# Kernel optimization log

Hardware: AMD Instinct MI355X
Metric: run time of the kernel (lower is better)

The kernel has to match this reference:

```python
"""Hybrid bidirectional encoder trunk: DEPTH interleaved layers, applied with the same weights to two request groups.

Layer l uses token mixer (l mod 2): even layers use dilated sliding-window attention (LongNet-style
mixture of dilations, denominator-weighted merge), odd layers use banded windowed grouped-query attention
with a learned per-head sink logit. Each mixer branch is widened Mamba-block style with a SiLU gate path.
Both use ALiBi. Every layer is adaLN-modulated by a per-sequence conditioning vector and post-normalised
with DeepNorm residual scaling: x <- LN(alpha*x + gate*mixer(x*(1+scale)+shift)).

Inputs : x_prompt (BATCH, SEQ, D_MODEL), x_sample (DEC_BATCH, DEC_SEQ, D_MODEL),
         c_prompt (BATCH, D_MODEL), c_sample (DEC_BATCH, D_MODEL), per-layer weights.
Outputs: (y_prompt (BATCH, SEQ, D_MODEL), y_sample (DEC_BATCH, DEC_SEQ, D_MODEL)).
"""
import jax, jax.numpy as jnp
from jax import lax
import numpy as np

D_MODEL = 1024
BATCH = 4
SEQ = 8192
DEPTH = 4
DEC_BATCH = 8
DEC_SEQ = 4096

N_MIXERS = 2
HEAD_DIM = 64
E_MIX = D_MODEL
A_GROUPS = ((128, 1), (512, 4), (2048, 16))
N_GROUPS_A = len(A_GROUPS)
H_A = E_MIX // HEAD_DIM
BLK_A = 64
QKV_A = 3 * N_GROUPS_A * E_MIX
IN_A = QKV_A + E_MIX
H_B = E_MIX // HEAD_DIM
KV_B = 4
REP_B = H_B // KV_B
WIN_B = 128
BLK_B = 128
DQ_B = H_B * HEAD_DIM
DKV_B = KV_B * HEAD_DIM
IN_B = DQ_B + 2 * DKV_B + E_MIX
N_LAYERS_A = (DEPTH + 1) // 2
N_LAYERS_B = DEPTH // 2
DEEPNORM_ALPHA = (2.0 * DEPTH) ** 0.25
DEEPNORM_BETA = (8.0 * DEPTH) ** -0.25
LN_EPS = 1e-5


def _alibi_slopes(n):
    return jnp.asarray(2.0 ** (-8.0 * np.arange(1, n + 1) / n), dtype=jnp.float32)


def _layernorm(h, g, b):
    h32 = h.astype(jnp.float32)
    mu = jnp.mean(h32, axis=-1, keepdims=True)
    var = jnp.mean(jnp.square(h32 - mu), axis=-1, keepdims=True)
    return ((h32 - mu) * lax.rsqrt(var + LN_EPS) * g.astype(jnp.float32) + b.astype(jnp.float32)).astype(h.dtype)


def _dilated_group(q, k, v, dil, n_side, slopes):
    """q,k,v: (B,S,H,Dh). Query t attends to t + dil*j, |j| <= n_side. Returns out (B,S,H,Dh) f32, lse (B,S,H)."""
    B, S, H, Dh = q.shape
    L = S // dil
    nb = -(-L // BLK_A)
    Lp = nb * BLK_A

    def to_res(t):
        t = t.reshape(B, L, dil, H, Dh).transpose(0, 2, 1, 3, 4)
        return jnp.pad(t, ((0, 0), (0, 0), (0, Lp - L), (0, 0), (0, 0)))

    def band(t):
        t = jnp.pad(t, ((0, 0), (0, 0), (BLK_A, BLK_A), (0, 0), (0, 0))).reshape(B, dil, nb + 2, BLK_A, H, Dh)
        return jnp.concatenate([t[:, :, :-2], t[:, :, 1:-1], t[:, :, 2:]], axis=3)

    qb = to_res(q).reshape(B, dil, nb, BLK_A, H, Dh)
    kb = band(to_res(k))
    vb = band(to_res(v))
    s = jnp.einsum('bgnqhd,bgnkhd->bgnhqk', qb, kb, preferred_element_type=jnp.float32) * (Dh ** -0.5)
    i = jnp.arange(BLK_A)[:, None]
    j = jnp.arange(3 * BLK_A)[None, :]
    rel = j - BLK_A - i
    kpos = jnp.arange(nb)[:, None, None] * BLK_A + (j - BLK_A)[None]
    valid = (jnp.abs(rel) <= n_side)[None] & (kpos >= 0) & (kpos < L)
    bias = -slopes[:, None, None] * (dil * jnp.abs(rel)).astype(jnp.float32)[None]
    s = jnp.where(valid[:, None], s + bias, -jnp.inf)
    m = jnp.max(s, axis=-1, keepdims=True)
    p = jnp.exp(s - m)
    den = jnp.sum(p, axis=-1, keepdims=True)
    o = jnp.einsum('bgnhqk,bgnkhd->bgnqhd', p / den, vb.astype(jnp.float32))
    lse = (m + jnp.log(den))[..., 0]
    o = o.reshape(B, dil, Lp, H, Dh)[:, :, :L].transpose(0, 2, 1, 3, 4).reshape(B, S, H, Dh)
    lse = lse.transpose(0, 1, 2, 4, 3).reshape(B, dil, Lp, H)[:, :, :L].transpose(0, 2, 1, 3).reshape(B, S, H)
    return o, lse


def _mixer_a(u, w_in, w_out):
    B, S, _ = u.shape
    proj = u @ w_in
    qkv = proj[..., :QKV_A].reshape(B, S, N_GROUPS_A, 3, H_A, HEAD_DIM)
    z = proj[..., QKV_A:]
    slopes = _alibi_slopes(H_A)
    outs, lses = [], []
    for g, (win, dil) in enumerate(A_GROUPS):
        o, l = _dilated_group(qkv[:, :, g, 0], qkv[:, :, g, 1], qkv[:, :, g, 2], dil, win // (2 * dil), slopes)
        outs.append(o)
        lses.append(l)
    wts = jax.nn.softmax(jnp.stack(lses), axis=0)[..., None]
    att = jnp.sum(wts * jnp.stack(outs), axis=0).reshape(B, S, E_MIX).astype(u.dtype)
    return (att * jax.nn.silu(z)) @ w_out


def _mixer_b(u, w_in, w_out, sink):
    B, S, _ = u.shape
    nb = S // BLK_B
    proj = u @ w_in
    q = proj[..., :DQ_B].reshape(B, nb, BLK_B, KV_B, REP_B, HEAD_DIM)
    k = proj[..., DQ_B:DQ_B + DKV_B].reshape(B, S, KV_B, HEAD_DIM)
    v = proj[..., DQ_B + DKV_B:DQ_B + 2 * DKV_B].reshape(B, S, KV_B, HEAD_DIM)
    z = proj[..., DQ_B + 2 * DKV_B:]

    def band(t):
        t = jnp.pad(t, ((0, 0), (BLK_B, BLK_B), (0, 0), (0, 0))).reshape(B, nb + 2, BLK_B, KV_B, HEAD_DIM)
        return jnp.concatenate([t[:, :-2], t[:, 1:-1], t[:, 2:]], axis=2)

    kb, vb = band(k), band(v)
    s = jnp.einsum('bnqgrd,bnkgd->bngrqk', q, kb, preferred_element_type=jnp.float32) * (HEAD_DIM ** -0.5)
    i = jnp.arange(BLK_B)[:, None]
    j = jnp.arange(3 * BLK_B)[None, :]
    rel = j - BLK_B - i
    kpos = jnp.arange(nb)[:, None, None] * BLK_B + (j - BLK_B)[None]
    valid = (jnp.abs(rel) <= WIN_B)[None] & (kpos >= 0) & (kpos < S)
    slopes = _alibi_slopes(H_B).reshape(KV_B, REP_B)
    bias = -slopes[:, :, None, None] * jnp.abs(rel).astype(jnp.float32)
    s = jnp.where(valid[:, None, None], s + bias, -jnp.inf)
    snk = sink.astype(jnp.float32).reshape(KV_B, REP_B)[:, :, None, None]
    m = jnp.maximum(jnp.max(s, axis=-1, keepdims=True), snk)
    p = jnp.exp(s - m)
    den = jnp.sum(p, axis=-1, keepdims=True) + jnp.exp(snk - m)
    o = jnp.einsum('bngrqk,bnkgd->bnqgrd', p / den, vb.astype(jnp.float32))
    o = o.reshape(B, S, E_MIX).astype(u.dtype)
    return (o * jax.nn.silu(z)) @ w_out


def _trunk(x, c, w_mod, b_mod, ln_g, ln_b, w_in_a, w_out_a, w_in_b, w_out_b, sink_b):
    for l in range(DEPTH):
        mod = jax.nn.silu(c) @ w_mod[l] + b_mod[l]
        shift, scale, gate = jnp.split(mod[:, None, :], 3, axis=-1)
        u = x * (1 + scale) + shift
        if l % N_MIXERS == 0:
            y = _mixer_a(u, w_in_a[l // N_MIXERS], w_out_a[l // N_MIXERS])
        else:
            y = _mixer_b(u, w_in_b[l // N_MIXERS], w_out_b[l // N_MIXERS], sink_b[l // N_MIXERS])
        x = _layernorm(DEEPNORM_ALPHA * x + gate * y, ln_g[l], ln_b[l])
    return x


def setup_inputs(seed: int = 0) -> dict:
    key = jax.random.key(seed)
    ks = jax.random.split(key, 15)
    f32 = jnp.float32
    d_sc = D_MODEL ** -0.5
    e_sc = E_MIX ** -0.5
    return {
        "x_prompt": jax.random.normal(ks[0], (BATCH, SEQ, D_MODEL), f32),
        "x_sample": jax.random.normal(ks[1], (DEC_BATCH, DEC_SEQ, D_MODEL), f32),
        "c_prompt": jax.random.normal(ks[2], (BATCH, D_MODEL), f32),
        "c_sample": jax.random.normal(ks[3], (DEC_BATCH, D_MODEL), f32),
        "w_mod": jax.random.normal(ks[4], (DEPTH, D_MODEL, 3 * D_MODEL), f32) * (0.5 * d_sc),
        "b_mod": jax.random.normal(ks[5], (DEPTH, 3 * D_MODEL), f32) * 0.01,
        "ln_g": 1.0 + 0.02 * jax.random.normal(ks[6], (DEPTH, D_MODEL), f32),
        "ln_b": 0.02 * jax.random.normal(ks[7], (DEPTH, D_MODEL), f32),
        "w_in_a": jax.random.normal(ks[8], (N_LAYERS_A, D_MODEL, IN_A), f32) * d_sc,
        "w_out_a": jax.random.normal(ks[9], (N_LAYERS_A, E_MIX, D_MODEL), f32) * (e_sc * DEEPNORM_BETA),
        "w_in_b": jax.random.normal(ks[10], (N_LAYERS_B, D_MODEL, IN_B), f32) * d_sc,
        "w_out_b": jax.random.normal(ks[11], (N_LAYERS_B, E_MIX, D_MODEL), f32) * (e_sc * DEEPNORM_BETA),
        "sink_b": jax.random.normal(ks[12], (N_LAYERS_B, H_B), f32),
    }


def reference(x_prompt, x_sample, c_prompt, c_sample, w_mod, b_mod, ln_g, ln_b,
              w_in_a, w_out_a, w_in_b, w_out_b, sink_b):
    y_prompt = _trunk(x_prompt, c_prompt, w_mod, b_mod, ln_g, ln_b, w_in_a, w_out_a, w_in_b, w_out_b, sink_b)
    y_sample = _trunk(x_sample, c_sample, w_mod, b_mod, ln_g, ln_b, w_in_a, w_out_a, w_in_b, w_out_b, sink_b)
    return (y_prompt, y_sample)
```

## Files before the change

kernel.hip:

```cpp
#include <hip/hip_runtime.h>
#include <hip/hip_cooperative_groups.h>
#include <cstdio>
#include <cstdint>
namespace cg = cooperative_groups;
namespace pg8 {
#define PG8_LAS __attribute__((address_space(3)))
typedef unsigned short bf16_t;
typedef short bf16x8 __attribute__((ext_vector_type(8)));
typedef float f32x4 __attribute__((ext_vector_type(4)));
typedef unsigned u32x4 __attribute__((ext_vector_type(4)));
constexpr int BM = 256, BK = 64, HALF = 128, HTB = HALF * BK * 2  , STAGE_BYTES = 8 * HTB, NXCD = 8, WGM = 8;

__host__ __device__ __forceinline__ int lds_byte(int r, int c) { const int st = (r >> 4) * 2 + (c >> 5), rr = r & 15, cc = c & 31, ob = rr * 64 + cc * 2; return st * 1024 + (ob ^ (((ob >> 9) & 1) << 5)); }
__host__ __device__ __forceinline__ void stage_rc(int b, int& R, int& C) { const int st = b / 1024, sb = b % 1024, swz = sb ^ (((sb >> 9) & 1) << 5); R = (st >> 1) * 16 + swz / 64; C = (st & 1) * 32 + (swz % 64) / 2; }
__host__ __device__ __forceinline__ int perm32(int rho) { const int n = rho >> 4, i = rho & 15; return 8 * (i >> 2) + 4 * n + (i & 3); }

struct Unit { int pm, pn; };
struct Gemm { const bf16_t* A; const bf16_t* Bt; int M, N, K; };

struct StaticOrder {
    int nM, nN, nwg, G, c;
    __host__ __device__ void init(int M, int N, int G_, int c_) { nM = M / BM; nN = N / BM; nwg = nM * nN; G = G_; c = c_; }
    __host__ __device__ bool next(int i, Unit& u) const {
        const long L = (long)i * G + c; if (L >= nwg) return false;
        int wgid = (int)L; { const int q = nwg / NXCD, r = nwg % NXCD, xcd = wgid % NXCD, off = wgid / NXCD; wgid = (xcd < r ? xcd * (q + 1) : r * (q + 1) + (xcd - r) * q) + off; }
        const int nig = WGM * nN, gid = wgid / nig, fm = gid * WGM, gsz = (nM - fm) < WGM ? (nM - fm) : WGM;
        u.pm = fm + ((wgid % nig) % gsz); u.pn = (wgid % nig) / gsz; return true;
    }
    __device__ __forceinline__ void a_ready(const Unit&) const {}
    __device__ __forceinline__ void done(const Unit&) const {}
};

__device__ __forceinline__ unsigned cvt_pk_bf16(float lo, float hi) { unsigned r; asm volatile("v_cvt_pk_bf16_f32 %0, %1, %2" : "=v"(r) : "v"(lo), "v"(hi)); return r; }
typedef float f32x2 __attribute__((ext_vector_type(2)));
__device__ __forceinline__ f32x2 gelu_pk(f32x2 v) {
    const f32x2 av = __builtin_elementwise_abs(v), d = av * 0.2316418882f + 1.0f;
    f32x2 t; t.x = __builtin_amdgcn_rcpf(d.x); t.y = __builtin_amdgcn_rcpf(d.y);
    f32x2 q = t * 0.5307027145f + (-0.7265760135f); q = q * t + 0.7107068705f; q = q * t + (-0.142248368f); q = q * t + 0.127414796f; q = q * t;
    const f32x2 s = (v * v) * (-0.72134752044f);
    f32x2 e; e.x = __builtin_amdgcn_exp2f(s.x); e.y = __builtin_amdgcn_exp2f(s.y);
    const f32x2 m = v * (q * e), r = v - m;
    f32x2 o; o.x = v.x < 0.f ? m.x : r.x; o.y = v.y < 0.f ? m.y : r.y; return o;
}

template <int ACT  > struct EpiBf16 {
    static constexpr bool PERM = true, AFTER_DRAIN = false; static_assert(ACT == 0 || ACT == 1, "EpiBf16: ACT is 0 (none) or 1 (gelu_pk)");
    bf16_t* O; int ldc; const float* bias; int split_cols; size_t split_stride; float scale0;
    __device__ __forceinline__ void operator()(const f32x4 (&acc)[2][2][4][2], const Unit& u, int wr, int wc, int fr, int fq) const {
        const int row0 = u.pm * BM + wr * 64 + fr; int colt = u.pn * BM; bf16_t* base = O;
        float sc = 1.f; if (split_cols) { const int t = colt / split_cols; base += (size_t)t * split_stride; colt -= t * split_cols; if (t == 0) sc = scale0; }
        const int col0 = colt + wc * 32 + 8 * fq, bcol0 = u.pn * BM + wc * 32 + 8 * fq;
        f32x4 bv[2][2];
#pragma unroll
        for (int bj = 0; bj < 2; ++bj)
#pragma unroll
            for (int n = 0; n < 2; ++n) bv[bj][n] = bias ? *(const f32x4*)(bias + bcol0 + bj * HALF + 4 * n) : (f32x4){0.f, 0.f, 0.f, 0.f};
#pragma unroll
        for (int ai = 0; ai < 2; ++ai)
#pragma unroll
            for (int m = 0; m < 4; ++m) { bf16_t* rowp = base + (size_t)(row0 + ai * HALF + m * 16) * ldc + col0;
#pragma unroll
                for (int bj = 0; bj < 2; ++bj) { f32x4 v0 = acc[ai][bj][m][0] + bv[bj][0], v1 = acc[ai][bj][m][1] + bv[bj][1];
                    if (ACT == 1) { f32x2 a = gelu_pk((f32x2){v0[0], v0[1]}), b = gelu_pk((f32x2){v0[2], v0[3]}), c = gelu_pk((f32x2){v1[0], v1[1]}), d = gelu_pk((f32x2){v1[2], v1[3]});
                        v0 = (f32x4){a.x, a.y, b.x, b.y}; v1 = (f32x4){c.x, c.y, d.x, d.y}; }
                    v0 = v0 * sc; v1 = v1 * sc; u32x4 w; w.x = cvt_pk_bf16(v0[0], v0[1]); w.y = cvt_pk_bf16(v0[2], v0[3]); w.z = cvt_pk_bf16(v1[0], v1[1]); w.w = cvt_pk_bf16(v1[2], v1[3]);
                    *(u32x4*)(rowp + bj * HALF) = w; } }
    }
};
struct EpiRes {
    static constexpr bool PERM = false, AFTER_DRAIN = false;
    const float* xa; const float* xb; float* out; const float* gate_base; float alpha;
    __device__ __forceinline__ void operator()(const f32x4 (&acc)[2][2][4][2], const Unit& u, int wr, int wc, int fr, int fq) const {
        const int rowt = u.pm * BM;
        const int b = rowt < 32768 ? (rowt >> 13) : 4 + ((rowt - 32768) >> 12);
        const float* xs = rowt < 32768 ? xa + (size_t)rowt * 1024 : xb + (size_t)(rowt - 32768) * 1024;
        float* os = out + (size_t)rowt * 1024;
        const float* gp = gate_base + b * 3072;
        const int col0 = u.pn * BM + wc * 32 + 4 * fq;
        f32x4 gv[2][2];
#pragma unroll
        for (int bj = 0; bj < 2; ++bj)
#pragma unroll
            for (int n = 0; n < 2; ++n) gv[bj][n] = *(const f32x4*)(gp + col0 + bj * HALF + n * 16);
#pragma unroll
        for (int ai = 0; ai < 2; ++ai)
#pragma unroll
            for (int m = 0; m < 4; ++m) { const size_t off = (size_t)(wr * 64 + fr + ai * HALF + m * 16) * 1024 + col0;
#pragma unroll
                for (int bj = 0; bj < 2; ++bj)
#pragma unroll
                    for (int n = 0; n < 2; ++n) { const f32x4 xv = *(const f32x4*)(xs + off + bj * HALF + n * 16);
                        *(f32x4*)(os + off + bj * HALF + n * 16) = xv * alpha + gv[bj][n] * acc[ai][bj][m][n]; } }
    }
};
template <class Epi, class Sched, bool ALIGN_EPI = false, bool SP2 = false>
__device__ __forceinline__ void gemm_phase(PG8_LAS unsigned char* lds, const Gemm g, const Sched& S, const Epi& E) {
    int tid_l = threadIdx.x; asm volatile("" : "+v"(tid_l));
    const int tid = tid_l, wid = __builtin_amdgcn_readfirstlane(tid >> 6), lane = tid & 63, wr = wid >> 2, wc = wid & 3, fr = lane & 15, fq = lane >> 4;
    const int K = g.K, nt = K / BK;
    unsigned voffA[2], voffB[2];
#pragma unroll
    for (int i = 0; i < 2; ++i) { int R, C; stage_rc(tid * 16 + i * 8192, R, C); const int Rb = Epi::PERM ? ((R & ~31) + perm32(R & 31)) : R;
        voffA[i] = (unsigned)(R * K + C) * 2u; voffB[i] = (unsigned)(Rb * K + C) * 2u; }
    const size_t kstep = (size_t)(BK * 2);
    const size_t hstep = (size_t)HALF * K * 2;
    const size_t tstep = 2 * hstep;
    const unsigned ldsw = (unsigned)wid * 1024u;
    const int aoff = lds_byte(wr * 64 + fr, fq * 8), boff = lds_byte(wc * 32 + fr, fq * 8);
#define PG8_SA(b, h) (((b) * 2 + (h)) * HTB)
#define PG8_SB(b, h) ((4 + (b) * 2 + (h)) * HTB)
#define PG8_STAGE(bufoff, gbase, voff) do { _Pragma("unroll") for (int _i = 0; _i < 2; ++_i) \
        __builtin_amdgcn_global_load_lds((const unsigned*)((const char*)(gbase) + (voff)[_i]), (PG8_LAS unsigned*)(lds + (bufoff) + ldsw + _i * 8192), 16, 0, 0); } while (0)
#define PG8_LDA(dst, b, h) do { _Pragma("unroll") for (int m = 0; m < 4; ++m) _Pragma("unroll") for (int k = 0; k < 2; ++k) dst[m][k] = *(const PG8_LAS bf16x8*)(lds + PG8_SA(b, h) + aoff + m * 2048 + k * 1024); } while (0)
#define PG8_LDB(dst, b, h) do { _Pragma("unroll") for (int n = 0; n < 2; ++n) _Pragma("unroll") for (int k = 0; k < 2; ++k) dst[n][k] = *(const PG8_LAS bf16x8*)(lds + PG8_SB(b, h) + boff + n * 2048 + k * 1024); } while (0)
#define PG8_MMA(ai, bj, At, Bt) do { __builtin_amdgcn_s_setprio(1); _Pragma("unroll") for (int m = 0; m < 4; ++m) _Pragma("unroll") for (int n = 0; n < 2; ++n) _Pragma("unroll") for (int k = 0; k < 2; ++k) \
        acc[ai][bj][m][n] = __builtin_amdgcn_mfma_f32_16x16x32_bf16(Bt[n][k], At[m][k], acc[ai][bj][m][n], 0, 0, 0); __builtin_amdgcn_s_setprio(0); } while (0)
#define PG8_WAIT_V(n) asm volatile("s_waitcnt vmcnt(" #n ")" ::: "memory")
#define PG8_WAIT_L(n) asm volatile("s_waitcnt lgkmcnt(" #n ")" ::: "memory")
#define PG8_BAR __builtin_amdgcn_s_barrier()
#define PG8_SCHED __builtin_amdgcn_sched_barrier(0)
    Unit cur, nxt; int ui = 0;
    if (!S.next(0, cur)) return;
    f32x4 acc[2][2][4][2];
#pragma unroll
    for (int a = 0; a < 2; ++a)
#pragma unroll
        for (int b = 0; b < 2; ++b)
#pragma unroll
            for (int m = 0; m < 4; ++m)
#pragma unroll
                for (int n = 0; n < 2; ++n) acc[a][b][m][n] = (f32x4){0.f, 0.f, 0.f, 0.f};
    bf16x8 At[4][2], B0[2][2], B1[2][2];
    const char* cA = (const char*)g.A + (size_t)cur.pm * tstep; const char* cB = (const char*)g.Bt + (size_t)cur.pn * tstep;
    S.a_ready(cur);
    if constexpr (SP2) {
        PG8_STAGE(PG8_SB(0, 0), cB, voffB); PG8_STAGE(PG8_SB(0, 1), cB + hstep, voffB); PG8_STAGE(PG8_SA(0, 0), cA, voffA); PG8_STAGE(PG8_SA(0, 1), cA + hstep, voffA);
        if (wr == 1) PG8_BAR;
        PG8_WAIT_V(2); PG8_BAR;
        PG8_STAGE(PG8_SB(1, 0), cB + kstep, voffB); PG8_STAGE(PG8_SA(1, 0), cA + kstep, voffA); PG8_STAGE(PG8_SB(1, 1), cB + hstep + kstep, voffB);
        PG8_WAIT_V(6); PG8_BAR;
    } else {
        PG8_STAGE(PG8_SB(0, 0), cB, voffB); PG8_STAGE(PG8_SA(0, 0), cA, voffA); PG8_STAGE(PG8_SB(0, 1), cB + hstep, voffB); PG8_STAGE(PG8_SA(0, 1), cA + hstep, voffA);
        if (wr == 1) PG8_BAR;
        PG8_WAIT_V(4); PG8_BAR;
        PG8_STAGE(PG8_SB(1, 0), cB + kstep, voffB); PG8_STAGE(PG8_SA(1, 0), cA + kstep, voffA); PG8_STAGE(PG8_SB(1, 1), cB + hstep + kstep, voffB);
        PG8_WAIT_V(6); PG8_BAR;
    }
    for (;;) {
        const bool has_next = S.next(ui + 1, nxt);
        const char* nA = has_next ? (const char*)g.A + (size_t)nxt.pm * tstep : cA; const char* nB = has_next ? (const char*)g.Bt + (size_t)nxt.pn * tstep : cB;
        for (int t = 0; t < nt; t += 2) {
            const bool last = (t == nt - 2);
            const char* a1 = cA + (size_t)(t + 1) * kstep;
            const char* a2 = last ? nA : cA + (size_t)(t + 2) * kstep; const char* b2 = last ? nB : cB + (size_t)(t + 2) * kstep;
            const char* a3 = a2 + kstep; const char* b3 = b2 + kstep;
            if (last && has_next) S.a_ready(nxt);
            if constexpr (SP2) {
            PG8_LDB(B0, 0, 0); PG8_LDB(B1, 0, 1); PG8_SCHED; PG8_LDA(At, 0, 0); PG8_STAGE(PG8_SA(1, 1), a1 + hstep, voffA);
            PG8_WAIT_V(8); PG8_WAIT_L(0); PG8_BAR; PG8_MMA(0, 0, At, B0); PG8_MMA(0, 1, At, B1); PG8_BAR; PG8_SCHED;
            PG8_LDA(At, 0, 1); PG8_STAGE(PG8_SB(0, 0), b2, voffB); PG8_STAGE(PG8_SB(0, 1), b2 + hstep, voffB); PG8_STAGE(PG8_SA(0, 0), a2, voffA);
            PG8_WAIT_V(8); PG8_WAIT_L(0); PG8_BAR; PG8_MMA(1, 0, At, B0); PG8_MMA(1, 1, At, B1); PG8_BAR; PG8_SCHED;
            PG8_LDB(B0, 1, 0); PG8_LDB(B1, 1, 1); PG8_SCHED; PG8_LDA(At, 1, 0); PG8_STAGE(PG8_SA(0, 1), a2 + hstep, voffA);
            PG8_WAIT_V(8); PG8_WAIT_L(0); PG8_BAR; PG8_MMA(0, 0, At, B0); PG8_MMA(0, 1, At, B1); PG8_BAR; PG8_SCHED;
            PG8_LDA(At, 1, 1); PG8_STAGE(PG8_SB(1, 0), b3, voffB); PG8_STAGE(PG8_SB(1, 1), b3 + hstep, voffB); PG8_STAGE(PG8_SA(1, 0), a3, voffA);
            PG8_WAIT_V(8); PG8_WAIT_L(0); PG8_BAR; PG8_MMA(1, 0, At, B0); PG8_MMA(1, 1, At, B1); PG8_BAR; PG8_SCHED;
            } else {
            PG8_LDB(B0, 0, 0); PG8_SCHED; PG8_LDA(At, 0, 0); PG8_STAGE(PG8_SA(1, 1), a1 + hstep, voffA);
            PG8_WAIT_L(8); PG8_BAR; PG8_WAIT_L(0); PG8_MMA(0, 0, At, B0); PG8_BAR; PG8_SCHED;
            PG8_LDB(B1, 0, 1); PG8_STAGE(PG8_SB(0, 0), b2, voffB);
            PG8_BAR; PG8_WAIT_L(0); PG8_MMA(0, 1, At, B1); PG8_BAR;
            PG8_LDA(At, 0, 1); PG8_STAGE(PG8_SA(0, 0), a2, voffA);
            PG8_BAR; PG8_WAIT_L(0); PG8_MMA(1, 0, At, B0); PG8_BAR; PG8_SCHED;
            PG8_STAGE(PG8_SB(0, 1), b2 + hstep, voffB);
            PG8_WAIT_V(6); PG8_BAR; PG8_MMA(1, 1, At, B1); PG8_BAR;
            PG8_LDB(B0, 1, 0); PG8_SCHED; PG8_LDA(At, 1, 0); PG8_STAGE(PG8_SA(0, 1), a2 + hstep, voffA);
            PG8_WAIT_L(8); PG8_BAR; PG8_WAIT_L(0); PG8_MMA(0, 0, At, B0); PG8_BAR; PG8_SCHED;
            PG8_LDB(B1, 1, 1); PG8_STAGE(PG8_SB(1, 0), b3, voffB);
            PG8_BAR; PG8_WAIT_L(0); PG8_MMA(0, 1, At, B1); PG8_BAR;
            PG8_LDA(At, 1, 1); PG8_STAGE(PG8_SA(1, 0), a3, voffA);
            PG8_BAR; PG8_WAIT_L(0); PG8_MMA(1, 0, At, B0); PG8_BAR; PG8_SCHED;
            PG8_STAGE(PG8_SB(1, 1), b3 + hstep, voffB);
            PG8_WAIT_V(6); PG8_BAR; PG8_MMA(1, 1, At, B1); PG8_BAR;
            }
        }
        if constexpr (ALIGN_EPI) { if (wr == 0) PG8_BAR; }
        if constexpr (!Epi::AFTER_DRAIN) { E(acc, cur, wr, wc, fr, fq); S.done(cur); }
        if (!has_next) break;
#pragma unroll
        for (int a = 0; a < 2; ++a)
#pragma unroll
            for (int b = 0; b < 2; ++b)
#pragma unroll
                for (int m = 0; m < 4; ++m)
#pragma unroll
                    for (int n = 0; n < 2; ++n) acc[a][b][m][n] = (f32x4){0.f, 0.f, 0.f, 0.f};
        cur = nxt; cA = nA; cB = nB; ++ui;
        if constexpr (ALIGN_EPI) { if (wr == 1) PG8_BAR; }
    }
    PG8_WAIT_V(0);
    if constexpr (!ALIGN_EPI) { if (wr == 0) PG8_BAR; }
    PG8_BAR;
    if constexpr (Epi::AFTER_DRAIN) { E.fused(acc, cur, wr, wc, fr, fq, lds, wid, lane); S.done(cur); }
#undef PG8_SA
#undef PG8_SB
#undef PG8_STAGE
#undef PG8_LDA
#undef PG8_LDB
#undef PG8_MMA
#undef PG8_WAIT_V
#undef PG8_WAIT_L
#undef PG8_BAR
#undef PG8_SCHED
}
}
constexpr int DM = 1024, NTOK = 65536, NPROMPT = 32768, NB = 12, DEPTH = 4;
constexpr int IN_A = 10240, IN_B = 2560;
constexpr int CH_A = 8192, NCH_A = 8, CH_B = 32768, NCH_B = 2;
constexpr float LN_EPS = 1e-5f;
constexpr float LOG2E = 1.4426950408889634f;
constexpr float CSCALE = 0.125f * LOG2E;
constexpr size_t MiB = 1u << 20;
constexpr size_t WS_MOD = 0, CTL_ZERO_BYTES = 1 * MiB;
constexpr size_t WS_WINA = 2 * MiB;
constexpr size_t WS_WOUTA = 42 * MiB;
constexpr size_t WS_WINB = 46 * MiB;
constexpr size_t WS_WOUTB = 56 * MiB;
constexpr size_t WS_U = 64 * MiB;
constexpr size_t WS_ATT = 192 * MiB;
constexpr size_t WS_PROJ = 320 * MiB;
constexpr size_t WS_END = 480 * MiB;
constexpr int LDS_BYTES = 147456;
constexpr int NWAVES = 8;

#define LAS __attribute__((address_space(3)))
typedef unsigned short bf16_t;
typedef short bf16x8 __attribute__((ext_vector_type(8)));
typedef short s16x4 __attribute__((ext_vector_type(4)));
typedef float f32x4 __attribute__((ext_vector_type(4)));
typedef float f32x2 __attribute__((ext_vector_type(2)));
typedef unsigned u32x4 __attribute__((ext_vector_type(4)));
typedef unsigned u32x2 __attribute__((ext_vector_type(2)));
typedef __bf16 bf16x2_t __attribute__((ext_vector_type(2)));
typedef short v4i16_t __attribute__((ext_vector_type(4)));

__device__ __forceinline__ unsigned cvtpk(float lo, float hi) { f32x2 v = {lo, hi}; bf16x2_t b = __builtin_convertvector(v, bf16x2_t); return __builtin_bit_cast(unsigned, b); }
__device__ __forceinline__ float bf_lo(unsigned w) { return __uint_as_float(w << 16); }
__device__ __forceinline__ float bf_hi(unsigned w) { return __uint_as_float(w & 0xffff0000u); }
__device__ __forceinline__ float silu_f(float z) { return z / (1.f + __expf(-z)); }
__device__ __forceinline__ int batch_of_row(int row) { return row < NPROMPT ? (row >> 13) : 4 + ((row - NPROMPT) >> 12); }
__device__ __forceinline__ float wave_sum(float v) {
#pragma unroll
    for (int o = 1; o < 64; o <<= 1) v += __shfl_xor(v, o);
    return v;
}

template <int D_, int NS, int QSTEP, int NSTEPS>
__device__ __forceinline__ void group_pass(const bf16_t* __restrict__ Pq, const bf16_t* __restrict__ Pk, const bf16_t* __restrict__ Pv, int pitch, int S, int t0, int tq,
                                           float slope2, LAS unsigned char* vl, int lane, float& m, float& l, f32x4 (&o)[4]) {
    const int i = lane & 15, g = lane >> 4;
    bf16x8 qb[2];
#pragma unroll
    for (int s = 0; s < 2; ++s) qb[s] = *(const bf16x8*)(Pq + (size_t)tq * pitch + 8 * g + 32 * s);
    const float relbase = (float)(-NS + 4 * g - QSTEP * i);
    const int lo_i = -(tq / D_), hi_i = (S - 1 - tq) / D_;
    const float lo = (float)(lo_i > -NS ? lo_i : -NS), hi = (float)(hi_i < NS ? hi_i : NS);
    const int vk = lane >> 3, vc = lane & 7;
    const bf16_t* kp = Pk + 8 * g;
    const bf16_t* vp = Pv + 8 * vc;
    LAS unsigned char* vw = vl + vk * 160 + vc * 16;
    LAS unsigned char* vb = vl + (4 * g + ((lane & 15) >> 2)) * 160 + 8 * (lane & 3);
    bf16x8 kn[2][2]; u32x4 vn[4];
#define ATT_LOAD(st_) do { \
        _Pragma("unroll") for (int t_ = 0; t_ < 2; ++t_) { int tk = t0 + D_ * (32 * (st_) + 16 * t_ + i - NS); tk = tk < 0 ? 0 : (tk > S - 1 ? S - 1 : tk); \
            _Pragma("unroll") for (int s = 0; s < 2; ++s) kn[t_][s] = *(const bf16x8*)(kp + (size_t)tk * pitch + 32 * s); } \
        _Pragma("unroll") for (int c = 0; c < 4; ++c) { int tk = t0 + D_ * (32 * (st_) + 8 * c + vk - NS); tk = tk < 0 ? 0 : (tk > S - 1 ? S - 1 : tk); \
            vn[c] = *(const u32x4*)(vp + (size_t)tk * pitch); } } while (0)
    ATT_LOAD(0);
#pragma unroll 1
    for (int st = 0; st < NSTEPS; ++st) {
        bf16x8 kc[2][2]; u32x4 vcur[4];
#pragma unroll
        for (int t_ = 0; t_ < 2; ++t_)
#pragma unroll
            for (int s = 0; s < 2; ++s) kc[t_][s] = kn[t_][s];
#pragma unroll
        for (int c = 0; c < 4; ++c) vcur[c] = vn[c];
        if (st + 1 < NSTEPS) ATT_LOAD(st + 1);
#pragma unroll
        for (int c = 0; c < 4; ++c) *(LAS u32x4*)(vw + c * 1280) = vcur[c];
        f32x4 sa[2];
#pragma unroll
        for (int t_ = 0; t_ < 2; ++t_) {
            sa[t_] = __builtin_amdgcn_mfma_f32_16x16x32_bf16(kc[t_][0], qb[0], (f32x4){0.f, 0.f, 0.f, 0.f}, 0, 0, 0);
            sa[t_] = __builtin_amdgcn_mfma_f32_16x16x32_bf16(kc[t_][1], qb[1], sa[t_], 0, 0, 0);
        }
        const float rb = relbase + (float)(32 * st);
        float sc[8];
#pragma unroll
        for (int t_ = 0; t_ < 2; ++t_)
#pragma unroll
            for (int r = 0; r < 4; ++r) {
                const float relf = rb + (float)(16 * t_ + r);
                const float v = fmaf(-slope2, fabsf(relf), sa[t_][r] * CSCALE);
                sc[4 * t_ + r] = (relf >= lo && relf <= hi) ? v : -1e30f;
            }
        float mx = fmaxf(fmaxf(fmaxf(sc[0], sc[1]), fmaxf(sc[2], sc[3])), fmaxf(fmaxf(sc[4], sc[5]), fmaxf(sc[6], sc[7])));
        mx = fmaxf(mx, __shfl_xor(mx, 16)); mx = fmaxf(mx, __shfl_xor(mx, 32));
        const float mn = fmaxf(m, mx), alpha = __builtin_amdgcn_exp2f(m - mn); m = mn;
        float ps = 0.f;
#pragma unroll
        for (int k = 0; k < 8; ++k) { sc[k] = __builtin_amdgcn_exp2f(sc[k] - mn); ps += sc[k]; }
        l = l * alpha + ps;
#pragma unroll
        for (int n = 0; n < 4; ++n) o[n] = o[n] * alpha;
        u32x4 pw; pw.x = cvtpk(sc[0], sc[1]); pw.y = cvtpk(sc[2], sc[3]); pw.z = cvtpk(sc[4], sc[5]); pw.w = cvtpk(sc[6], sc[7]);
        const bf16x8 pb = __builtin_bit_cast(bf16x8, pw);
#pragma unroll
        for (int n = 0; n < 4; ++n) {
            const s16x4 v0 = __builtin_bit_cast(s16x4, __builtin_amdgcn_ds_read_tr16_b64_v4i16((LAS v4i16_t*)(vb + n * 32)));
            const s16x4 v1 = __builtin_bit_cast(s16x4, __builtin_amdgcn_ds_read_tr16_b64_v4i16((LAS v4i16_t*)(vb + n * 32 + 2560)));
            const bf16x8 va = (bf16x8){v0[0], v0[1], v0[2], v0[3], v1[0], v1[1], v1[2], v1[3]};
            o[n] = __builtin_amdgcn_mfma_f32_16x16x32_bf16(va, pb, o[n], 0, 0, 0);
        }
    }
#undef ATT_LOAD
}

__device__ __forceinline__ void attn_store(const bf16_t* __restrict__ Pz, int pitch, int tq, bf16_t* __restrict__ orow0  , int lane, float l, const f32x4 (&o)[4]) {
    const int g = lane >> 4;
    float lt = l + __shfl_xor(l, 16); lt = lt + __shfl_xor(lt, 32);
    const float inv = 1.f / lt;
#pragma unroll
    for (int n = 0; n < 4; ++n) {
        const u32x2 zw = *(const u32x2*)(Pz + (size_t)tq * pitch + 16 * n + 4 * g);
        const float a0 = o[n][0] * inv * silu_f(bf_lo(zw.x)), a1 = o[n][1] * inv * silu_f(bf_hi(zw.x));
        const float a2 = o[n][2] * inv * silu_f(bf_lo(zw.y)), a3 = o[n][3] * inv * silu_f(bf_hi(zw.y));
        u32x2 w; w.x = cvtpk(a0, a1); w.y = cvtpk(a2, a3);
        *(u32x2*)(orow0 + (size_t)tq * 1024 + 16 * n + 4 * g) = w;
    }
}

__device__ __forceinline__ void attn_a_phase(const bf16_t* P, bf16_t* A, int S, LAS unsigned char* lds, int wave, int lane_in) {
    int lane = lane_in; asm volatile("" : "+v"(lane));
    LAS unsigned char* vl = lds + wave * 5120;
    for (int bu = blockIdx.x; bu < 256; bu += gridDim.x) {
        const int tile = bu >> 3, hp = bu & 7;
#pragma unroll 1
        for (int it = 0; it < 4; ++it) {
            const int idx = it * 8 + wave, h = 2 * hp + (idx >> 4), res = idx & 15;
            const int tc = tile * 256 + res, seq0 = (tc / S) * S, t0 = tc - seq0, tq = t0 + 16 * (lane & 15);
            const bf16_t* Ps = P + (size_t)seq0 * IN_A + h * 64;
            const float slope = __builtin_amdgcn_exp2f(-0.5f * (float)(h + 1)) * LOG2E;
            float m = -1e30f, l = 0.f; f32x4 o[4];
#pragma unroll
            for (int n = 0; n < 4; ++n) o[n] = (f32x4){0.f, 0.f, 0.f, 0.f};
            group_pass<1, 64, 16, 12>(Ps, Ps + 1024, Ps + 2048, IN_A, S, t0, tq, slope, vl, lane, m, l, o);
            group_pass<4, 64, 4, 6>(Ps + 3072, Ps + 4096, Ps + 5120, IN_A, S, t0, tq, slope * 4.f, vl, lane, m, l, o);
            group_pass<16, 64, 1, 5>(Ps + 6144, Ps + 7168, Ps + 8192, IN_A, S, t0, tq, slope * 16.f, vl, lane, m, l, o);
            attn_store(Ps + 9216, IN_A, tq, A + (size_t)seq0 * 1024 + h * 64, lane, l, o);
        }
    }
}
__device__ __forceinline__ void attn_b_phase(const bf16_t* P, bf16_t* A, int S, const float* sink, LAS unsigned char* lds, int wave, int lane_in) {
    int lane = lane_in; asm volatile("" : "+v"(lane));
    LAS unsigned char* vl = lds + wave * 5120;
    for (int bu = blockIdx.x; bu < 256; bu += gridDim.x) {
        const int tile = bu >> 1, hh = bu & 1;
#pragma unroll 1
        for (int it = 0; it < 16; ++it) {
            const int idx = it * 8 + wave, h = 8 * hh + (idx >> 4), sub = idx & 15;
            const int tc = tile * 256 + 16 * sub, seq0 = (tc / S) * S, t0 = tc - seq0, tq = t0 + (lane & 15);
            const bf16_t* Ps = P + (size_t)seq0 * IN_B;
            const float slope = __builtin_amdgcn_exp2f(-0.5f * (float)(h + 1)) * LOG2E;
            float m = sink[h] * LOG2E, l = (lane < 16) ? 1.f : 0.f; f32x4 o[4];
#pragma unroll
            for (int n = 0; n < 4; ++n) o[n] = (f32x4){0.f, 0.f, 0.f, 0.f};
            group_pass<1, 128, 1, 9>(Ps + h * 64, Ps + 1024 + (h >> 2) * 64, Ps + 1280 + (h >> 2) * 64, IN_B, S, t0, tq, slope, vl, lane, m, l, o);
            attn_store(Ps + 1536 + h * 64, IN_B, tq, A + (size_t)seq0 * 1024 + h * 64, lane, l, o);
        }
    }
}

__device__ __forceinline__ unsigned f2bf(float f) { unsigned u = __builtin_bit_cast(unsigned, f); return (u + 0x7fffu + ((u >> 16) & 1u)) >> 16; }
__device__ __forceinline__ unsigned pk2(float lo, float hi) { return f2bf(lo) | (f2bf(hi) << 16); }
__device__ __forceinline__ void transpose_item(const float* __restrict__ W, int K, int N, bf16_t* __restrict__ WT, LAS float* scr, int item, int lane) {
    const int nblk = N / 32, kb = item / nblk, nb = item % nblk, k0 = 64 * kb, n0 = 32 * nb;
#pragma unroll 8
    for (int i = 0; i < 32; ++i) { const int kk = 2 * i + (lane >> 5); scr[kk * 33 + (lane & 31)] = W[(size_t)(k0 + kk) * N + n0 + (lane & 31)]; }
    asm volatile("s_waitcnt lgkmcnt(0)" ::: "memory");
    const int c = lane & 7;
#pragma unroll
    for (int j = 0; j < 4; ++j) { const int n = (lane >> 3) + 8 * j; const LAS float* s = scr + (8 * c) * 33 + n;
        u32x4 o; o.x = pk2(s[0 * 33], s[1 * 33]); o.y = pk2(s[2 * 33], s[3 * 33]); o.z = pk2(s[4 * 33], s[5 * 33]); o.w = pk2(s[6 * 33], s[7 * 33]);
        *(u32x4*)(WT + (size_t)(n0 + n) * K + k0 + 8 * c) = o; }
    asm volatile("s_waitcnt lgkmcnt(0)" ::: "memory");
}

struct Args {
    const float *x_prompt, *x_sample, *c_prompt, *c_sample, *w_mod, *b_mod, *ln_g, *ln_b, *w_in_a, *w_out_a, *w_in_b, *w_out_b, *sink_b;
    float* out; unsigned char* ws; int ph_lo, ph_hi;
};

__global__ void __launch_bounds__(NWAVES * 64, 2) mk_fwd(Args a) {
    extern __shared__ __attribute__((aligned(16))) unsigned char lds_raw[];
    LAS unsigned char* lds = (LAS unsigned char*)lds_raw;
    cg::grid_group grid = cg::this_grid();
    const int tid = threadIdx.x, lane = tid & 63, wave = __builtin_amdgcn_readfirstlane(tid >> 6);
    const int G = gridDim.x, gw = blockIdx.x * NWAVES + wave, NGW = G * NWAVES;
    unsigned char* ws = a.ws;
    float* mod = (float*)(ws + WS_MOD);
    bf16_t* WinA = (bf16_t*)(ws + WS_WINA); bf16_t* WoutA = (bf16_t*)(ws + WS_WOUTA); bf16_t* WinB = (bf16_t*)(ws + WS_WINB); bf16_t* WoutB = (bf16_t*)(ws + WS_WOUTB);
    bf16_t* U = (bf16_t*)(ws + WS_U); bf16_t* ATT = (bf16_t*)(ws + WS_ATT); bf16_t* PROJ = (bf16_t*)(ws + WS_PROJ);
    int pc = 0;
#define RUN() (a.ph_lo <= pc && pc < a.ph_hi)
#define SEAM() do { if (a.ph_lo <= pc && pc + 1 < a.ph_hi) grid.sync(); ++pc; } while (0)

    if (RUN()) {
        LAS float* scr = (LAS float*)(lds + wave * 16384);
        constexpr int I_INA = 16 * (IN_A / 32), I_OUT = 16 * 32, I_INB = 16 * (IN_B / 32);
        constexpr int NITEMS = 2 * I_INA + 2 * I_OUT + 2 * I_INB + 2 * I_OUT;
        for (int it = gw; it < NITEMS; it += NGW) {
            int r = it;
            if (r < 2 * I_INA) { const int li = r / I_INA; transpose_item(a.w_in_a + (size_t)li * DM * IN_A, DM, IN_A, WinA + (size_t)li * IN_A * DM, scr, r % I_INA, lane); continue; } r -= 2 * I_INA;
            if (r < 2 * I_OUT) { const int li = r / I_OUT; transpose_item(a.w_out_a + (size_t)li * DM * DM, DM, DM, WoutA + (size_t)li * DM * DM, scr, r % I_OUT, lane); continue; } r -= 2 * I_OUT;
            if (r < 2 * I_INB) { const int li = r / I_INB; transpose_item(a.w_in_b + (size_t)li * DM * IN_B, DM, IN_B, WinB + (size_t)li * IN_B * DM, scr, r % I_INB, lane); continue; } r -= 2 * I_INB;
            { const int li = r / I_OUT; transpose_item(a.w_out_b + (size_t)li * DM * DM, DM, DM, WoutB + (size_t)li * DM * DM, scr, r % I_OUT, lane); }
        }
        __syncthreads();
        LAS float* sc = (LAS float*)lds;
        for (int item = blockIdx.x; item < 192; item += G) {
            const int l = item / 48, r = item % 48, cgp = r >> 3, ks = r & 7;
            __syncthreads();
            for (int e = tid; e < NB * 128; e += NWAVES * 64) { const int b = e >> 7, k = ks * 128 + (e & 127);
                const float cv = b < 4 ? a.c_prompt[b * DM + k] : a.c_sample[(b - 4) * DM + k]; sc[e] = silu_f(cv); }
            __syncthreads();
            const int col = cgp * 512 + tid;
            float acc[NB];
#pragma unroll
            for (int b = 0; b < NB; ++b) acc[b] = 0.f;
            const float* wp = a.w_mod + ((size_t)l * DM + ks * 128) * 3072 + col;
#pragma unroll 4
            for (int k = 0; k < 128; ++k) { const float w = wp[(size_t)k * 3072];
#pragma unroll
                for (int b = 0; b < NB; ++b) acc[b] = fmaf(sc[b * 128 + k], w, acc[b]); }
            const float bias = (ks == 0) ? a.b_mod[l * 3072 + col] : 0.f;
#pragma unroll
            for (int b = 0; b < NB; ++b) atomicAdd(mod + ((size_t)l * NB + b) * 3072 + col, acc[b] + bias);
        }
    }
    SEAM();

    if (RUN()) {
        for (int row = gw; row < NTOK; row += NGW) {
            const int b = batch_of_row(row);
            const float* xr = row < NPROMPT ? a.x_prompt + (size_t)row * DM : a.x_sample + (size_t)(row - NPROMPT) * DM;
            const float* mp = mod + (size_t)b * 3072;
#pragma unroll
            for (int j = 0; j < 4; ++j) { const int c = 4 * lane + 256 * j;
                const f32x4 xv = *(const f32x4*)(xr + c), sh = *(const f32x4*)(mp + c), scl = *(const f32x4*)(mp + 1024 + c);
                const f32x4 uv = xv * (scl + 1.f) + sh;
                u32x2 w; w.x = cvtpk(uv[0], uv[1]); w.y = cvtpk(uv[2], uv[3]);
                *(u32x2*)(U + (size_t)row * DM + c) = w; }
        }
    }
    SEAM();

#pragma unroll 1
    for (int l = 0; l < DEPTH; ++l) {
        const bool isA = (l & 1) == 0; const int li = l >> 1;
        const int nch = isA ? NCH_A : NCH_B, chrows = isA ? CH_A : CH_B, ncols = isA ? IN_A : IN_B;
        const bf16_t* Win = isA ? WinA + (size_t)li * IN_A * DM : WinB + (size_t)li * IN_B * DM;
        const bf16_t* Wout = isA ? WoutA + (size_t)li * DM * DM : WoutB + (size_t)li * DM * DM;
#pragma unroll 1
        for (int c = 0; c < nch; ++c) {
            if (RUN()) {
                pg8::Gemm g{U + (size_t)c * chrows * DM, Win, chrows, ncols, DM}; pg8::StaticOrder S; S.init(chrows, ncols, G, (int)blockIdx.x);
                pg8::EpiBf16<0> E{PROJ, ncols, nullptr, 0, 0, 1.f};
#ifndef NO_GEMM_IN
                pg8::gemm_phase<pg8::EpiBf16<0>, pg8::StaticOrder, true, true>(lds, g, S, E);
#endif
            }
            SEAM();
            if (RUN()) {
                const int row0 = c * chrows; const int S_ = row0 < NPROMPT ? 8192 : 4096;
#ifndef NO_ATT
                if (isA) attn_a_phase(PROJ, ATT + (size_t)row0 * DM, S_, lds, wave, lane);
                else attn_b_phase(PROJ, ATT + (size_t)row0 * DM, S_, a.sink_b + li * 16, lds, wave, lane);
#endif
            }
            SEAM();
        }
        if (RUN()) {
            pg8::Gemm g{ATT, Wout, NTOK, DM, DM}; pg8::StaticOrder S; S.init(NTOK, DM, G, (int)blockIdx.x);
            pg8::EpiRes E{l == 0 ? a.x_prompt : a.out, l == 0 ? a.x_sample : a.out + (size_t)NPROMPT * DM, a.out, mod + (size_t)l * NB * 3072 + 2048, 1.681792830507429f};
#ifndef NO_GEMM_OUT
            pg8::gemm_phase<pg8::EpiRes, pg8::StaticOrder, true, true>(lds, g, S, E);
#endif
        }
        SEAM();
        if (RUN()) {
            const float* gam = a.ln_g + l * DM; const float* bet = a.ln_b + l * DM;
            for (int row = gw; row < NTOK; row += NGW) {
                float* xr = a.out + (size_t)row * DM;
                f32x4 v[4]; float s = 0.f;
#pragma unroll
                for (int j = 0; j < 4; ++j) { v[j] = *(const f32x4*)(xr + 4 * lane + 256 * j); s += (v[j][0] + v[j][1]) + (v[j][2] + v[j][3]); }
                const float mean = wave_sum(s) * (1.f / DM); float s2 = 0.f;
#pragma unroll
                for (int j = 0; j < 4; ++j) { v[j] = v[j] - mean; s2 += (v[j][0] * v[j][0] + v[j][1] * v[j][1]) + (v[j][2] * v[j][2] + v[j][3] * v[j][3]); }
                const float rstd = 1.f / sqrtf(wave_sum(s2) * (1.f / DM) + LN_EPS);
                const int b = batch_of_row(row);
                const float* mp = mod + ((size_t)(l + 1) * NB + b) * 3072;
#pragma unroll
                for (int j = 0; j < 4; ++j) { const int cc = 4 * lane + 256 * j;
                    const f32x4 xo = v[j] * rstd * *(const f32x4*)(gam + cc) + *(const f32x4*)(bet + cc);
                    *(f32x4*)(xr + cc) = xo;
                    if (l + 1 < DEPTH) { const f32x4 sh = *(const f32x4*)(mp + cc), scl = *(const f32x4*)(mp + 1024 + cc); const f32x4 uv = xo * (scl + 1.f) + sh;
                        u32x2 w; w.x = cvtpk(uv[0], uv[1]); w.y = cvtpk(uv[2], uv[3]); *(u32x2*)(U + (size_t)row * DM + cc) = w; } }
            }
        }
        SEAM();
    }
#undef RUN
#undef SEAM
}

constexpr int N_PHASES = 2 + 2 * (2 * NCH_A + 2) + 2 * (2 * NCH_B + 2);
#ifndef ONE_LAUNCH
#define ONE_LAUNCH 1
#endif

extern "C" void kernel_launch(void* const* d_in, const int* in_sizes, int n_in, void* d_out, int out_size, void* d_ws, size_t ws_size, hipStream_t stream) {
    static int grid = 0;
    if (grid == 0) {
        if (n_in != 13 || out_size != NTOK * DM || ws_size < WS_END) { fprintf(stderr, "kernel_launch: unexpected shapes (n_in %d, out %d, ws %zu)\n", n_in, out_size, ws_size); grid = -1; return; }
        int dev = 0, cus = 0, per_cu = 0;
        (void)hipGetDevice(&dev); (void)hipDeviceGetAttribute(&cus, hipDeviceAttributeMultiprocessorCount, dev);
        if (hipFuncSetAttribute((const void*)mk_fwd, hipFuncAttributeMaxDynamicSharedMemorySize, LDS_BYTES) != hipSuccess) { fprintf(stderr, "kernel_launch: hipFuncSetAttribute failed\n"); grid = -1; return; }
        if (hipOccupancyMaxActiveBlocksPerMultiprocessor(&per_cu, (const void*)mk_fwd, NWAVES * 64, LDS_BYTES) != hipSuccess || per_cu < 1) per_cu = 1;
        (void)hipGetLastError();
        if (cus <= 0) cus = 256;
        grid = cus * per_cu;
    }
    if (grid < 0) return;
    (void)hipMemsetAsync((char*)d_ws + WS_MOD, 0, CTL_ZERO_BYTES, stream);
    Args a{};
    a.x_prompt = (const float*)d_in[0]; a.x_sample = (const float*)d_in[1]; a.c_prompt = (const float*)d_in[2]; a.c_sample = (const float*)d_in[3];
    a.w_mod = (const float*)d_in[4]; a.b_mod = (const float*)d_in[5]; a.ln_g = (const float*)d_in[6]; a.ln_b = (const float*)d_in[7];
    a.w_in_a = (const float*)d_in[8]; a.w_out_a = (const float*)d_in[9]; a.w_in_b = (const float*)d_in[10]; a.w_out_b = (const float*)d_in[11]; a.sink_b = (const float*)d_in[12];
    a.out = (float*)d_out; a.ws = (unsigned char*)d_ws;
#if ONE_LAUNCH
    a.ph_lo = 0; a.ph_hi = N_PHASES;
    void* params[] = {&a};
    hipError_t e = hipLaunchCooperativeKernel((const void*)mk_fwd, dim3(grid), dim3(NWAVES * 64), params, LDS_BYTES, stream);
    if (e != hipSuccess) fprintf(stderr, "kernel_launch: cooperative launch failed: %s (grid %d)\n", hipGetErrorString(e), grid);
#else
    for (int k = 0; k < N_PHASES; ++k) { a.ph_lo = k; a.ph_hi = k + 1; hipLaunchKernelGGL(mk_fwd, dim3(grid), dim3(NWAVES * 64), LDS_BYTES, stream, a); }
#endif
}
```

Measured before the change: 8.733 ms.

## Replace cooperative grid.sync with hierarchical per-XCD atomic barrier

Adds a two-level software grid barrier. Workgroups first count arrivals per XCD, then one leader per XCD arrives at a top-level counter and releases its local group through a per-XCD generation word. All phase seams after the first now use this barrier instead of cooperative-groups grid.sync. The aim is to cut cross-die atomic contention and the fixed cost of grid.sync at each phase boundary. In exchange it adds spin loops with sleep and a timeout escape, relies on the workspace barrier words being zeroed, and takes a fragile dependence on memory-ordering correctness.

```diff
diff --git a/kernel.hip b/kernel.hip
--- a/kernel.hip
+++ b/kernel.hip
@@ -221,6 +221,7 @@
 constexpr float CSCALE = 0.125f * LOG2E;
 constexpr size_t MiB = 1u << 20;
 constexpr size_t WS_MOD = 0, CTL_ZERO_BYTES = 1 * MiB;
+constexpr size_t WS_BAR = 640 * 1024;
 constexpr size_t WS_WINA = 2 * MiB;
 constexpr size_t WS_WOUTA = 42 * MiB;
 constexpr size_t WS_WINB = 46 * MiB;
@@ -252,6 +253,74 @@
 #pragma unroll
     for (int o = 1; o < 64; o <<= 1) v += __shfl_xor(v, o);
     return v;
+}
+
+#define XB_TMO      128
+#define XB_XCNT(j)  (256  + 64 * (j))
+#define XB_XSUB(j)  (1280 + 64 * (j))
+#define XB_XGEN(j)  (2304 + 64 * (j))
+#define XB_TOP      3328
+#define XB_TOPGEN   3392
+#define XCD_BAR_WORDS 3456
+#define XB_SPIN_CAP (1u << 18)
+
+__device__ __forceinline__ unsigned xb_ld(unsigned* p)              { return __hip_atomic_load(p, __ATOMIC_RELAXED, __HIP_MEMORY_SCOPE_AGENT); }
+__device__ __forceinline__ unsigned xb_add(unsigned* p, unsigned v) { return __hip_atomic_fetch_add(p, v, __ATOMIC_RELAXED, __HIP_MEMORY_SCOPE_AGENT); }
+__device__ __forceinline__ unsigned xb_xcc_id() { return (unsigned)__builtin_amdgcn_s_getreg((3 << 11) | 20) & 0xFu; }
+#define XB_SPIN(cond, bar) do { unsigned _sp = 0; while (cond) { __builtin_amdgcn_s_sleep(1); \
+    if ((++_sp & 255u) == 0u) { if (xb_ld(&(bar)[XB_TMO])) break; if (_sp > XB_SPIN_CAP) { atomicAdd(&(bar)[XB_TMO], 1u); break; } } } } while (0)
+
+struct XcdBarrier {
+    unsigned* bar; unsigned x;
+    volatile LAS unsigned* st;
+};
+
+__device__ __forceinline__ XcdBarrier xcd_barrier_post(unsigned* bar, volatile LAS unsigned* st) {
+    XcdBarrier b; b.bar = bar; b.x = xb_xcc_id(); b.st = st;
+    if (threadIdx.x == 0) (void)xb_add(&bar[XB_XCNT(b.x)], 1u);
+    return b;
+}
+__device__ __forceinline__ void xcd_barrier_complete(unsigned* bar, unsigned x, unsigned& nloc, unsigned& nx) {
+    const unsigned G = gridDim.x * gridDim.y * gridDim.z;
+    unsigned sum, cnt, mine, sp = 0u;
+    for (;;) {
+        sum = 0u; cnt = 0u; mine = 0u;
+#pragma unroll
+        for (unsigned j = 0; j < 16; ++j) { const unsigned c = xb_ld(&bar[XB_XCNT(j)]); sum += c; cnt += (c > 0u) ? 1u : 0u; mine = (j == x) ? c : mine; }
+        if (sum == G) break;
+        __builtin_amdgcn_s_sleep(1);
+        if ((++sp & 255u) == 0u) { if (xb_ld(&bar[XB_TMO])) break; if (sp > XB_SPIN_CAP) { atomicAdd(&bar[XB_TMO], 1u); break; } }
+    }
+    nloc = mine > 0u ? mine : 1u; nx = cnt > 0u ? cnt : 1u;
+}
+
+__device__ __forceinline__ void xcd_barrier(const XcdBarrier& b) {
+    asm volatile("s_waitcnt vmcnt(0)" ::: "memory");
+    __syncthreads();
+    if (threadIdx.x == 0) {
+        unsigned* bar = b.bar;
+        __builtin_amdgcn_s_waitcnt(0);
+        unsigned nloc = b.st[0], nx = b.st[1];
+        if (nloc == 0u) { xcd_barrier_complete(bar, b.x, nloc, nx); b.st[0] = nloc; b.st[1] = nx; }
+        const unsigned old = xb_add(&bar[XB_XSUB(b.x)], 1u);
+        const unsigned gen = old / nloc;
+        if (old + 1u == (gen + 1u) * nloc) {
+            __builtin_amdgcn_fence(__ATOMIC_RELEASE, "agent");
+            asm volatile("s_waitcnt vmcnt(0)" ::: "memory");
+            const unsigned og = xb_add(&bar[XB_TOP], 1u);
+            const unsigned tg = og / nx;
+            if (og + 1u == (tg + 1u) * nx) xb_add(&bar[XB_TOPGEN], 1u);
+            else XB_SPIN(xb_ld(&bar[XB_TOPGEN]) == tg, bar);
+            __builtin_amdgcn_fence(__ATOMIC_ACQUIRE, "agent");
+            xb_add(&bar[XB_XGEN(b.x)], 1u);
+            asm volatile("s_waitcnt vmcnt(0)" ::: "memory");
+        } else {
+            XB_SPIN(xb_ld(&bar[XB_XGEN(b.x)]) == gen, bar);
+            __builtin_amdgcn_fence(__ATOMIC_ACQUIRE, "agent");
+            asm volatile("s_waitcnt vmcnt(0)" ::: "memory");
+        }
+    }
+    __syncthreads();
 }
 
 template <int D_, int NS, int QSTEP, int NSTEPS>
@@ -411,9 +480,14 @@
     float* mod = (float*)(ws + WS_MOD);
     bf16_t* WinA = (bf16_t*)(ws + WS_WINA); bf16_t* WoutA = (bf16_t*)(ws + WS_WOUTA); bf16_t* WinB = (bf16_t*)(ws + WS_WINB); bf16_t* WoutB = (bf16_t*)(ws + WS_WOUTB);
     bf16_t* U = (bf16_t*)(ws + WS_U); bf16_t* ATT = (bf16_t*)(ws + WS_ATT); bf16_t* PROJ = (bf16_t*)(ws + WS_PROJ);
+    volatile LAS unsigned* bst = (volatile LAS unsigned*)(lds + 131072 + 64);
+    if (tid < 2) bst[tid] = 0u;
+    __syncthreads();
+    XcdBarrier bar; bar.bar = (unsigned*)(ws + WS_BAR); bar.x = 0; bar.st = bst;
+    if (a.ph_hi - a.ph_lo > 1) bar = xcd_barrier_post((unsigned*)(ws + WS_BAR), bst);
     int pc = 0;
 #define RUN() (a.ph_lo <= pc && pc < a.ph_hi)
-#define SEAM() do { if (a.ph_lo <= pc && pc + 1 < a.ph_hi) grid.sync(); ++pc; } while (0)
+#define SEAM() do { if (a.ph_lo <= pc && pc + 1 < a.ph_hi) { if (pc == 0) grid.sync(); else xcd_barrier(bar); } ++pc; } while (0)
 
     if (RUN()) {
         LAS float* scr = (LAS float*)(lds + wave * 16384);
```

Result: faster. 8.219 ms (-5.9%).
